# Kernel tuning notes

Hardware: AMD Instinct MI355X
Metric: run time of the kernel (lower is better)

The kernel has to match this reference:

```python
"""Hybrid autoregressive decoder trunk, 4 layers, pre-RMSNorm, plain residual adds.

Even layers: one combined input projection feeds two parallel mixers whose columns
partition the projection output:
  A: chunked gMLP spatial gating (chunks of 128 positions, causal 128x128 mixing per
     channel group),
  B: MoBA block-sparse attention (key blocks of 256, per-query top-3 fully-past blocks
     chosen by q . mean(k), plus the causal own block; selected blocks gathered).
Odd layers: mixer C, LongNet-style dilated sliding-window attention with
(window, dilation) = (128,1), (512,4), (2048,16); the three outputs per head are merged
with weights proportional to their softmax denominators.
Every branch also gets a SiLU gate path of its own width (Mamba-block style) from the
same input projection; gated branch outputs are concatenated into one output projection.
No positional encoding (NoPE). Final RMSNorm.

Inputs:  x (BATCH, SEQ, D_MODEL) float32 plus parameters (see setup_inputs).
Output:  (BATCH, SEQ, D_MODEL).
"""
import jax, jax.numpy as jnp
from jax import lax

D_MODEL = 1024
BATCH = 16
SEQ = 4096
DEPTH = 4

A_WIDTH = D_MODEL // 2
A_GROUPS = 4
A_GROUP_CH = A_WIDTH // A_GROUPS
A_CHUNK = 128
B_HEAD_DIM = 64
B_HEADS = (D_MODEL // 2) // B_HEAD_DIM
B_WIDTH = B_HEADS * B_HEAD_DIM
MOBA_BLOCK = 256
MOBA_TOPK = 3
MOBA_Q_CHUNK = 8
C_HEAD_DIM = 64
C_HEADS = D_MODEL // C_HEAD_DIM
C_WIDTH = C_HEADS * C_HEAD_DIM
DILATED_CONFIGS = ((128, 1), (512, 4), (2048, 16))
DIL_BLOCK = 128
EVEN_IN = 3 * A_WIDTH + 4 * B_WIDTH
EVEN_MIX = A_WIDTH + B_WIDTH
ODD_IN = 4 * C_WIDTH
N_EVEN = (DEPTH + 1) // 2
N_ODD = DEPTH // 2
NORM_EPS = 1e-6


def rms_norm(x, g):
    xf = x.astype(jnp.float32)
    y = xf * lax.rsqrt(jnp.mean(xf * xf, axis=-1, keepdims=True) + NORM_EPS)
    return (y * g.astype(jnp.float32)).astype(x.dtype)


def layer_norm(x, g, b):
    xf = x.astype(jnp.float32)
    mu = jnp.mean(xf, axis=-1, keepdims=True)
    xc = xf - mu
    y = xc * lax.rsqrt(jnp.mean(xc * xc, axis=-1, keepdims=True) + NORM_EPS)
    return (y * g.astype(jnp.float32) + b.astype(jnp.float32)).astype(x.dtype)


def chunked_gmlp(u, v, ln_g, ln_b, w_s, b_s):
    """u, v: (B,S,A_WIDTH); w_s: (G,T,T); b_s: (G,T). Returns u * (tril(W_s) v + b)."""
    Bn, S, _ = u.shape
    u = jax.nn.gelu(u)
    v = layer_norm(jax.nn.gelu(v), ln_g, ln_b)
    vc = v.reshape(Bn, S // A_CHUNK, A_CHUNK, A_GROUPS, A_GROUP_CH)
    w = jnp.tril(w_s).astype(v.dtype)
    mixed = jnp.einsum('gts,bnsgc->bntgc', w, vc) + b_s.T.astype(v.dtype)[None, None, :, :, None]
    return u * mixed.reshape(Bn, S, A_WIDTH)


def moba_attention(q, k, v):
    """q, k, v: (B,S,H,dh) -> (B,S,H,dh). Causal MoBA with gathered key/value blocks."""
    Bn, S, H, dh = q.shape
    Sp = -(-S // MOBA_BLOCK) * MOBA_BLOCK
    pad = ((0, 0), (0, Sp - S), (0, 0), (0, 0))
    q, k, v = [jnp.pad(t, pad).transpose(0, 2, 1, 3) for t in (q, k, v)]
    nb = Sp // MOBA_BLOCK
    topk = min(MOBA_TOPK, nb)
    scale = dh ** -0.5
    kb = k.reshape(Bn, H, nb, MOBA_BLOCK, dh)
    vb = v.reshape(Bn, H, nb, MOBA_BLOCK, dh)
    k_mean = jnp.mean(kb.astype(jnp.float32), axis=3)
    gate = jnp.einsum('bhsd,bhnd->bhsn', q.astype(jnp.float32), k_mean)
    pos = jnp.arange(Sp)
    past = jnp.arange(nb)[None, :] < (pos // MOBA_BLOCK)[:, None]
    gate = jnp.where(past[None, None], gate, -jnp.inf)
    top_val, top_idx = lax.top_k(gate, topk)
    sel_valid = jnp.isfinite(top_val)
    flat_idx = (jnp.arange(Bn)[:, None, None, None] * H
                + jnp.arange(H)[None, :, None, None]) * nb + top_idx
    kb_flat = kb.reshape(Bn * H * nb, MOBA_BLOCK, dh)
    vb_flat = vb.reshape(Bn * H * nb, MOBA_BLOCK, dh)
    Tq = MOBA_Q_CHUNK
    n_q = Sp // Tq
    q_ch = q.reshape(Bn, H, n_q, Tq, dh).transpose(2, 0, 1, 3, 4)
    idx_ch = flat_idx.reshape(Bn, H, n_q, Tq, topk).transpose(2, 0, 1, 3, 4)
    val_ch = sel_valid.reshape(Bn, H, n_q, Tq, topk).transpose(2, 0, 1, 3, 4)
    n_sel = topk * MOBA_BLOCK

    def step(args):
        qc, ic, vc_, c = args
        blk = (c * Tq) // MOBA_BLOCK
        k_sel = jnp.take(kb_flat, ic, axis=0)
        v_sel = jnp.take(vb_flat, ic, axis=0)
        k_own = lax.dynamic_slice_in_dim(k, blk * MOBA_BLOCK, MOBA_BLOCK, axis=2)
        v_own = lax.dynamic_slice_in_dim(v, blk * MOBA_BLOCK, MOBA_BLOCK, axis=2)
        l_sel = jnp.einsum('bhqd,bhqnkd->bhqnk', qc, k_sel).astype(jnp.float32) * scale
        l_sel = jnp.where(vc_[..., None], l_sel, -jnp.inf).reshape(Bn, H, Tq, n_sel)
        l_own = jnp.einsum('bhqd,bhkd->bhqk', qc, k_own).astype(jnp.float32) * scale
        qpos = c * Tq + jnp.arange(Tq)
        kpos = blk * MOBA_BLOCK + jnp.arange(MOBA_BLOCK)
        l_own = jnp.where((kpos[None, :] <= qpos[:, None])[None, None], l_own, -jnp.inf)
        p = jax.nn.softmax(jnp.concatenate([l_sel, l_own], axis=-1), axis=-1)
        p_sel = p[..., :n_sel].reshape(Bn, H, Tq, topk, MOBA_BLOCK).astype(v.dtype)
        p_own = p[..., n_sel:].astype(v.dtype)
        return (jnp.einsum('bhqnk,bhqnkd->bhqd', p_sel, v_sel)
                + jnp.einsum('bhqk,bhkd->bhqd', p_own, v_own))

    out = lax.map(step, (q_ch, idx_ch, val_ch, jnp.arange(n_q)))
    out = out.transpose(1, 0, 3, 2, 4).reshape(Bn, Sp, H, dh)
    return out[:, :S]


def dilated_window_attention(q, k, v, window, dil):
    """Each query t attends to t, t-d, ..., t-window (keys gathered by stride d).
    Implemented as a banded causal window of window//d steps on each residue-mod-d
    subsequence. Returns normalised output (B,S,H,dh) and log-denominator (B,S,H)."""
    Bn, S, H, dh = q.shape
    n_back = window // dil
    L = DIL_BLOCK
    span = dil * L
    Sp = -(-S // span) * span
    M = Sp // dil
    nb = M // L

    def to_blocks(t):
        t = jnp.pad(t, ((0, 0), (0, Sp - S), (0, 0), (0, 0)))
        return t.reshape(Bn, M, dil, H, dh).transpose(0, 2, 1, 3, 4).reshape(Bn, dil, nb, L, H, dh)

    def with_prev(t):
        prev = jnp.pad(t, ((0, 0), (0, 0), (1, 0), (0, 0), (0, 0), (0, 0)))[:, :, :-1]
        return jnp.concatenate([prev, t], axis=3)

    qb, kb, vb = to_blocks(q), to_blocks(k), to_blocks(v)
    kc, vc = with_prev(kb), with_prev(vb)
    logits = jnp.einsum('brnihd,brnjhd->brnhij', qb, kc).astype(jnp.float32) * (dh ** -0.5)
    i = jnp.arange(L)[:, None]
    j = jnp.arange(2 * L)[None, :]
    rel = L + i - j
    band = (rel >= 0) & (rel <= n_back)
    valid = band[None] & ((jnp.arange(nb)[:, None, None] > 0) | (j >= L)[None])
    logits = jnp.where(valid[None, None, :, None], logits, -jnp.inf)
    m = jnp.max(logits, axis=-1, keepdims=True)
    p = jnp.exp(logits - m)
    den = jnp.sum(p, axis=-1)
    o = jnp.einsum('brnhij,brnjhd->brnihd', p.astype(v.dtype), vc).astype(jnp.float32)
    o = o / den.transpose(0, 1, 2, 4, 3)[..., None]
    lse = (m[..., 0] + jnp.log(den)).transpose(0, 1, 2, 4, 3)
    o = o.reshape(Bn, dil, M, H, dh).transpose(0, 2, 1, 3, 4).reshape(Bn, Sp, H, dh)[:, :S]
    lse = lse.reshape(Bn, dil, M, H).transpose(0, 2, 1, 3).reshape(Bn, Sp, H)[:, :S]
    return o, lse


def dilated_mixture(q, k, v):
    outs, lses = [], []
    for window, dil in DILATED_CONFIGS:
        o, l = dilated_window_attention(q, k, v, window, dil)
        outs.append(o)
        lses.append(l)
    wts = jax.nn.softmax(jnp.stack(lses, axis=0), axis=0)
    y = jnp.einsum('gbsh,gbshd->bshd', wts, jnp.stack(outs, axis=0))
    return y.astype(q.dtype)


def even_layer(hn, w_in, w_out, ln_g, ln_b, w_s, b_s):
    Bn, S, _ = hn.shape
    z = hn @ w_in
    cuts = [A_WIDTH, 2 * A_WIDTH, 3 * A_WIDTH, 3 * A_WIDTH + B_WIDTH,
            3 * A_WIDTH + 2 * B_WIDTH, 3 * A_WIDTH + 3 * B_WIDTH]
    u, v, g_a, q, k, vv, g_b = jnp.split(z, cuts, axis=-1)
    y_a = chunked_gmlp(u, v, ln_g, ln_b, w_s, b_s) * jax.nn.silu(g_a)
    hs = (Bn, S, B_HEADS, B_HEAD_DIM)
    y_b = moba_attention(q.reshape(hs), k.reshape(hs), vv.reshape(hs)).reshape(Bn, S, B_WIDTH)
    y_b = y_b * jax.nn.silu(g_b)
    return jnp.concatenate([y_a, y_b], axis=-1) @ w_out


def odd_layer(hn, w_in, w_out):
    Bn, S, _ = hn.shape
    z = hn @ w_in
    q, k, v, g = jnp.split(z, [C_WIDTH, 2 * C_WIDTH, 3 * C_WIDTH], axis=-1)
    hs = (Bn, S, C_HEADS, C_HEAD_DIM)
    y = dilated_mixture(q.reshape(hs), k.reshape(hs), v.reshape(hs)).reshape(Bn, S, C_WIDTH)
    return (y * jax.nn.silu(g)) @ w_out


def setup_inputs(seed: int = 0) -> dict:
    key = jax.random.key(seed)
    ks = jax.random.split(key, 11)
    f32 = jnp.float32
    nrm = jax.random.normal
    return {
        "x": nrm(ks[0], (BATCH, SEQ, D_MODEL), f32),
        "norm_g": 1.0 + 0.05 * nrm(ks[1], (DEPTH, D_MODEL), f32),
        "final_norm_g": 1.0 + 0.05 * nrm(ks[2], (D_MODEL,), f32),
        "ab_w_in": nrm(ks[3], (N_EVEN, D_MODEL, EVEN_IN), f32) * D_MODEL ** -0.5,
        "ab_w_out": nrm(ks[4], (N_EVEN, EVEN_MIX, D_MODEL), f32) * EVEN_MIX ** -0.5,
        "gmlp_ln_g": 1.0 + 0.05 * nrm(ks[5], (N_EVEN, A_WIDTH), f32),
        "gmlp_ln_b": 0.02 * nrm(ks[6], (N_EVEN, A_WIDTH), f32),
        "gmlp_w_s": nrm(ks[7], (N_EVEN, A_GROUPS, A_CHUNK, A_CHUNK), f32) * A_CHUNK ** -0.5,
        "gmlp_b_s": 1.0 + 0.1 * nrm(ks[8], (N_EVEN, A_GROUPS, A_CHUNK), f32),
        "c_w_in": nrm(ks[9], (N_ODD, D_MODEL, ODD_IN), f32) * D_MODEL ** -0.5,
        "c_w_out": nrm(ks[10], (N_ODD, C_WIDTH, D_MODEL), f32) * C_WIDTH ** -0.5,
    }


def reference(x, norm_g, final_norm_g, ab_w_in, ab_w_out, gmlp_ln_g, gmlp_ln_b,
              gmlp_w_s, gmlp_b_s, c_w_in, c_w_out):
    h = x
    for layer in range(DEPTH):
        idx = layer // 2
        hn = rms_norm(h, norm_g[layer])
        if layer % 2 == 0:
            h = h + even_layer(hn, ab_w_in[idx], ab_w_out[idx], gmlp_ln_g[idx],
                               gmlp_ln_b[idx], gmlp_w_s[idx], gmlp_b_s[idx])
        else:
            h = h + odd_layer(hn, c_w_in[idx], c_w_out[idx])
    return rms_norm(h, final_norm_g)
```

## Files before the change

### kernel.hip

```cpp
#include <hip/hip_runtime.h>
#include <hip/hip_cooperative_groups.h>
#include <cstdio>
#include <cstdint>
#include <cmath>
namespace cg = cooperative_groups;
namespace pg8 {
#define PG8_LAS __attribute__((address_space(3)))
typedef unsigned short bf16_t;
typedef short bf16x8 __attribute__((ext_vector_type(8)));
typedef float f32x4 __attribute__((ext_vector_type(4)));
typedef unsigned u32x4 __attribute__((ext_vector_type(4)));
constexpr int BM = 256, BK = 64, HALF = 128, HTB = HALF * BK * 2  , STAGE_BYTES = 8 * HTB, NXCD = 8, WGM = 8;

__host__ __device__ __forceinline__ int lds_byte(int r, int c) { const int st = (r >> 4) * 2 + (c >> 5), rr = r & 15, cc = c & 31, ob = rr * 64 + cc * 2; return st * 1024 + (ob ^ (((ob >> 9) & 1) << 5)); }
__host__ __device__ __forceinline__ void stage_rc(int b, int& R, int& C) { const int st = b / 1024, sb = b % 1024, swz = sb ^ (((sb >> 9) & 1) << 5); R = (st >> 1) * 16 + swz / 64; C = (st & 1) * 32 + (swz % 64) / 2; }
__host__ __device__ __forceinline__ int perm32(int rho) { const int n = rho >> 4, i = rho & 15; return 8 * (i >> 2) + 4 * n + (i & 3); }

struct Unit { int pm, pn; };
struct Gemm { const bf16_t* A; const bf16_t* Bt; int M, N, K; };

struct StaticOrder {
    int nM, nN, nwg, G, c;
    __host__ __device__ void init(int M, int N, int G_, int c_) { nM = M / BM; nN = N / BM; nwg = nM * nN; G = G_; c = c_; }
    __host__ __device__ bool next(int i, Unit& u) const {
// ... 259 lines not shown
}
}
#define GAS __attribute__((address_space(1)))
#define LAS __attribute__((address_space(3)))
typedef unsigned short bf16;
typedef unsigned v4u __attribute__((ext_vector_type(4)));
typedef unsigned v2u __attribute__((ext_vector_type(2)));
typedef float f32x4 __attribute__((ext_vector_type(4)));
typedef float f32x16 __attribute__((ext_vector_type(16)));
typedef short bf16x8 __attribute__((ext_vector_type(8)));
typedef short s16x4 __attribute__((ext_vector_type(4)));
#define LDS_WAIT() asm volatile("s_waitcnt lgkmcnt(0)" ::: "memory")
using pg8::cvt_pk_bf16; using pg8::NORM_EPS; using pg8::QSCALE;

constexpr int NWAVES = 8, NTHREADS = 512;
constexpr int D = 1024, BATCH = 16, SEQ = 4096, M = BATCH * SEQ;
constexpr int EVEN_IN = 3584, ODD_IN = 4096;
constexpr size_t MiB = 1u << 20;
constexpr size_t WS_WE_IN = 0, WS_WE_OUT = 14 * MiB, WS_WO_IN = 18 * MiB, WS_WO_OUT = 34 * MiB, WS_WS = 38 * MiB, WS_SSQ = 39 * MiB, WS_KMP = 43 * MiB,
                 WS_HB = 44 * MiB, WS_Y = 172 * MiB, WS_Z = 300 * MiB, WS_CTL = 812 * MiB, WS_END = 813 * MiB;
constexpr int LDS_BYTES = 131072 + 1024 + 16384;

__device__ __forceinline__ unsigned f2bf(float f) { unsigned u = __builtin_bit_cast(unsigned, f); return (u + 0x7fffu + ((u >> 16) & 1u)) >> 16; }
__device__ __forceinline__ unsigned pk2(float lo, float hi) { return f2bf(lo) | (f2bf(hi) << 16); }
__device__ __forceinline__ float bf_lo(unsigned w) { return __builtin_bit_cast(float, w << 16); }
__device__ __forceinline__ float bf_hi(unsigned w) { return __builtin_bit_cast(float, w & 0xffff0000u); }
__device__ __forceinline__ float wave_sum(float v) {
#pragma unroll
    for (int o = 1; o < 64; o <<= 1) v += __shfl_xor(v, o);
    return v;
// ... 50 lines not shown
        if (lane < 16) { ssqp[(size_t)m * 16 + lane] = (lane == 0) ? s : 0.f; ssqp[(size_t)m2 * 16 + lane] = (lane == 0) ? s2 : 0.f; }
    }
}

__device__ __forceinline__ void phase_gmlp(const Args& A, int li, LAS unsigned char* lds, int vcu, int G, int wave, int lane) {
    const bf16* Z = (const bf16*)(A.ws + WS_Z); bf16* Y = (bf16*)(A.ws + WS_Y);
    const bf16* wst = (const bf16*)(A.ws + WS_WS) + (size_t)li * 4 * 128 * 128;
    const float* lng = A.ln_g + li * 512; const float* lnb = A.ln_b + li * 512; const float* bs = A.b_s + li * 4 * 128;
    const int r32 = lane & 31, hi = lane >> 5, grp = lane >> 4, qq = (lane & 15) >> 2, pp = lane & 3;
    float gg[8], gb[8];
#pragma unroll
    for (int j = 0; j < 8; ++j) { gg[j] = lng[8 * lane + j]; gb[j] = lnb[8 * lane + j]; }
    for (int u = vcu; u < M / 128; u += G) {
        const size_t row0 = (size_t)u * 128;
#pragma unroll 1
        for (int r4 = 0; r4 < 16; r4 += 4) {
            v4u wv[4];
#pragma unroll
            for (int k = 0; k < 4; ++k) wv[k] = *(const v4u*)(Z + (row0 + wave * 16 + r4 + k) * EVEN_IN + 512 + 8 * lane);
#pragma unroll
            for (int k = 0; k < 4; ++k) {
                const int s = wave * 16 + r4 + k; const v4u w = wv[k];
                float x[8] = {bf_lo(w.x), bf_hi(w.x), bf_lo(w.y), bf_hi(w.y), bf_lo(w.z), bf_hi(w.z), bf_lo(w.w), bf_hi(w.w)};
                float sm = 0.f;
#pragma unroll
                for (int j = 0; j < 8; ++j) sm += x[j];
                const float mean = wave_sum(sm) * (1.f / 512.f); float sq = 0.f;
#pragma unroll
                for (int j = 0; j < 8; ++j) { x[j] -= mean; sq += x[j] * x[j]; }
                const float rstd = __builtin_amdgcn_rsqf(wave_sum(sq) * (1.f / 512.f) + NORM_EPS);
#pragma unroll
                for (int j = 0; j < 8; ++j) x[j] = x[j] * rstd * gg[j] + gb[j];
                v4u o; o.x = cvtpk_s(x[0], x[1]); o.y = cvtpk_s(x[2], x[3]); o.z = cvtpk_s(x[4], x[5]); o.w = cvtpk_s(x[6], x[7]);
                *(LAS v4u*)(lds + ((s >> 3) * 16 + (lane >> 2)) * 512 + (s & 7) * 64 + (lane & 3) * 16) = o;
            }
        }
        __syncthreads();
        const int g = wave >> 1;
#pragma unroll 1
        for (int t2 = 0; t2 < 2; ++t2) {
            const int tt = (wave & 1) * 2 + t2;
            f32x16 acc[4];
#pragma unroll
            for (int ct = 0; ct < 4; ++ct) acc[ct] = f32x16{};
            const bf16* wrow = wst + ((size_t)g * 128 + 32 * tt + r32) * 128 + 8 * hi;
            const int nks = 2 * (tt + 1);
            bf16x8 bw[8];
#pragma unroll
            for (int ks = 0; ks < 8; ++ks) bw[ks] = (ks < nks) ? *(const bf16x8*)(wrow + 16 * ks) : bf16x8{};
#pragma unroll
            for (int ks = 0; ks < 8; ++ks) if (ks < nks) {
                const bf16x8 bfrag = bw[ks];
#pragma unroll
                for (int ct = 0; ct < 4; ++ct) {
                    const LAS unsigned char* p = lds + ((2 * ks + hi) * 16 + 4 * g + ct) * 512 + qq * 64 + (16 * (grp & 1) + 4 * pp) * 2;
                    const s16x4 lo = vtr(p), hi4 = vtr(p + 256);
                    const bf16x8 afrag = (bf16x8){lo[0], lo[1], lo[2], lo[3], hi4[0], hi4[1], hi4[2], hi4[3]};
                    acc[ct] = __builtin_amdgcn_mfma_f32_32x32x16_bf16(afrag, bfrag, acc[ct], 0, 0, 0);
                }
            }
            const int t = 32 * tt + r32; const size_t row = row0 + t; const float bias = bs[g * 128 + t];
            v2u ub[4][4], gb2[4][4];
#pragma unroll
            for (int ct = 0; ct < 4; ++ct)
#pragma unroll
                for (int rq = 0; rq < 4; ++rq) { const int c = g * 128 + 32 * ct + 8 * rq + 4 * hi; ub[ct][rq] = *(const v2u*)(Z + row * EVEN_IN + c); gb2[ct][rq] = *(const v2u*)(Z + row * EVEN_IN + 1024 + c); }
// ... 22 lines not shown
    for (int d0 = 0; d0 < 4; ++d0) kf[d0] = *(const bf16x8*)(kp + 16 * d0);
    vv[0] = *(const v4u*)vp0; vv[1] = *(const v4u*)vp1; vv[2] = *(const v4u*)vp2; vv[3] = *(const v4u*)vp3;
    f32x16 s = f32x16{};
#pragma unroll
    for (int d0 = 0; d0 < 4; ++d0) s = __builtin_amdgcn_mfma_f32_32x32x16_bf16(kf[d0], qf[d0], s, 0, 0, 0);
#pragma unroll
    for (int it = 0; it < 4; ++it) *(LAS v4u*)(vl + (it * 2 + ((lane & 7) >> 2)) * 512 + (lane >> 3) * 64 + (lane & 3) * 16) = vv[it];
    if (domask) {
#pragma unroll
        for (int r = 0; r < 16; ++r) if (!mask(crow(r, hi))) s[r] = -INFINITY;
    }
    float mt = s[0];
#pragma unroll
    for (int r = 1; r < 16; ++r) mt = fmaxf(mt, s[r]);
    mt = fmaxf(mt, __shfl_xor(mt, 32));
    const float mn = fmaxf(st.m, mt);
    if (__any(mn > st.m)) {
        const float f = __builtin_amdgcn_exp2f(st.m - mn); st.l *= f; st.m = mn;
#pragma unroll
        for (int r = 0; r < 16; ++r) { st.o0[r] *= f; st.o1[r] *= f; }
    }
    float ps = 0.f;
#pragma unroll
    for (int r = 0; r < 16; ++r) { s[r] = __builtin_amdgcn_exp2f(s[r] - st.m); ps += s[r]; }
    st.l += ps;
    v4u pw0, pw1;
    pw0.x = cvtpk_s(s[0], s[1]); pw0.y = cvtpk_s(s[2], s[3]); pw0.z = cvtpk_s(s[4], s[5]); pw0.w = cvtpk_s(s[6], s[7]);
    pw1.x = cvtpk_s(s[8], s[9]); pw1.y = cvtpk_s(s[10], s[11]); pw1.z = cvtpk_s(s[12], s[13]); pw1.w = cvtpk_s(s[14], s[15]);
    const bf16x8 pf0 = __builtin_bit_cast(bf16x8, pw0), pf1 = __builtin_bit_cast(bf16x8, pw1);
    const LAS unsigned char* tb = vl + (4 * hi + qq) * 64 + (16 * (grp & 1) + 4 * pp) * 2;
#define VFRAG(ks, d0) ({ const s16x4 lo_ = vtr(tb + ((2 * (ks)) * 2 + (d0)) * 512), hi_ = vtr(tb + ((2 * (ks) + 1) * 2 + (d0)) * 512); (bf16x8){lo_[0], lo_[1], lo_[2], lo_[3], hi_[0], hi_[1], hi_[2], hi_[3]}; })
    st.o0 = __builtin_amdgcn_mfma_f32_32x32x16_bf16(VFRAG(0, 0), pf0, st.o0, 0, 0, 0);
// ... 69 lines not shown
    if (MODE == 1) {
#pragma unroll
        for (int r = 0; r < 16; ++r) if (crow(r, hi) > r32) s[r] = -INFINITY;
    } else if (MODE == 2) {
#pragma unroll
        for (int r = 0; r < 16; ++r) s[r] = keep ? s[r] : -INFINITY;
    } else if (MODE == 3) {
        const int ddh = dd0 - 4 * hi, kmh = kmin - 4 * hi;
#pragma unroll
        for (int r = 0; r < 16; ++r) { const int c = (r & 3) + 8 * (r >> 2); if ((unsigned)(ddh - c) > 128u || c < kmh) s[r] = -INFINITY; }
    }
    float mt = s[0];
#pragma unroll
    for (int r = 1; r < 16; ++r) mt = fmaxf(mt, s[r]);
    mt = fmaxf(mt, __shfl_xor(mt, 32));
    const float mn = fmaxf(st.m, mt);
    if (__any(mn > st.m)) {
        const float f = __builtin_amdgcn_exp2f(st.m - mn); st.l *= f; st.m = mn;
#pragma unroll
        for (int r = 0; r < 16; ++r) { st.o0[r] *= f; st.o1[r] *= f; }
    }
    float ps = 0.f;
#pragma unroll
    for (int r = 0; r < 16; ++r) { s[r] = __builtin_amdgcn_exp2f(s[r] - st.m); ps += s[r]; }
    st.l += ps;
    v4u pw0, pw1;
    pw0.x = cvtpk_s(s[0], s[1]); pw0.y = cvtpk_s(s[2], s[3]); pw0.z = cvtpk_s(s[4], s[5]); pw0.w = cvtpk_s(s[6], s[7]);
    pw1.x = cvtpk_s(s[8], s[9]); pw1.y = cvtpk_s(s[10], s[11]); pw1.z = cvtpk_s(s[12], s[13]); pw1.w = cvtpk_s(s[14], s[15]);
    const bf16x8 pf0 = __builtin_bit_cast(bf16x8, pw0), pf1 = __builtin_bit_cast(bf16x8, pw1);
    const LAS unsigned char* tb = vl + (4 * hi + qq) * 64 + (16 * (grp & 1) + 4 * pp) * 2;
#define VFRAG(ks, d0) ({ const s16x4 lo_ = vtr(tb + ((2 * (ks)) * 2 + (d0)) * 512), hi_ = vtr(tb + ((2 * (ks) + 1) * 2 + (d0)) * 512); (bf16x8){lo_[0], lo_[1], lo_[2], lo_[3], hi_[0], hi_[1], hi_[2], hi_[3]}; })
    st.o0 = __builtin_amdgcn_mfma_f32_32x32x16_bf16(VFRAG(0, 0), pf0, st.o0, 0, 0, 0);
// ... 8 lines not shown
    const int r32 = lane & 31, hi = lane >> 5, grp = lane >> 4, qq = (lane & 15) >> 2, pp = lane & 3;
    f32x16 s = f32x16{};
#pragma unroll
    for (int d0 = 0; d0 < 4; ++d0) {
        const bf16x8 kf = *(const LAS bf16x8*)(kb + r32 * 128 + (((2 * d0 + hi) ^ (r32 & 7)) << 4));
        s = __builtin_amdgcn_mfma_f32_32x32x16_bf16(kf, qf[d0], s, 0, 0, 0);
    }
    if (domask) {
#pragma unroll
        for (int r = 0; r < 16; ++r) if (!mask(crow(r, hi))) s[r] = -INFINITY;
    }
    float mt = s[0];
#pragma unroll
    for (int r = 1; r < 16; ++r) mt = fmaxf(mt, s[r]);
    mt = fmaxf(mt, __shfl_xor(mt, 32));
    const float mn = fmaxf(st.m, mt);
    if (__any(mn > st.m)) {
        const float f = __builtin_amdgcn_exp2f(st.m - mn); st.l *= f; st.m = mn;
#pragma unroll
        for (int r = 0; r < 16; ++r) { st.o0[r] *= f; st.o1[r] *= f; }
    }
    float ps = 0.f;
#pragma unroll
    for (int r = 0; r < 16; ++r) { s[r] = __builtin_amdgcn_exp2f(s[r] - st.m); ps += s[r]; }
    st.l += ps;
    v4u pw0, pw1;
    pw0.x = cvtpk_s(s[0], s[1]); pw0.y = cvtpk_s(s[2], s[3]); pw0.z = cvtpk_s(s[4], s[5]); pw0.w = cvtpk_s(s[6], s[7]);
    pw1.x = cvtpk_s(s[8], s[9]); pw1.y = cvtpk_s(s[10], s[11]); pw1.z = cvtpk_s(s[12], s[13]); pw1.w = cvtpk_s(s[14], s[15]);
    const bf16x8 pf0 = __builtin_bit_cast(bf16x8, pw0), pf1 = __builtin_bit_cast(bf16x8, pw1);
    const LAS unsigned char* tb = vl + (4 * hi + qq) * 64 + (16 * (grp & 1) + 4 * pp) * 2;
#define VFRAG(ks, d0) ({ const s16x4 lo_ = vtr(tb + ((2 * (ks)) * 2 + (d0)) * 512), hi_ = vtr(tb + ((2 * (ks) + 1) * 2 + (d0)) * 512); (bf16x8){lo_[0], lo_[1], lo_[2], lo_[3], hi_[0], hi_[1], hi_[2], hi_[3]}; })
    st.o0 = __builtin_amdgcn_mfma_f32_32x32x16_bf16(VFRAG(0, 0), pf0, st.o0, 0, 0, 0);
// ... 12 lines not shown
        const v4u k0 = *(const LAS v4u*)(kb + ko), k1 = *(const LAS v4u*)(kb + 4096 + ko);
        s0 = __builtin_amdgcn_mfma_f32_32x32x16_bf16(__builtin_bit_cast(bf16x8, k0), qf[d0], s0, 0, 0, 0);
        s1 = __builtin_amdgcn_mfma_f32_32x32x16_bf16(__builtin_bit_cast(bf16x8, k1), qf[d0], s1, 0, 0, 0);
    }
    if (M0 == 1 || M1 == 1) {
#pragma unroll
        for (int r = 0; r < 16; ++r) {
            if (M0 == 1) { if (crow(r, hi) > r32) s0[r] = -INFINITY; }
            if (M1 == 1) { if (crow(r, hi) > r32) s1[r] = -INFINITY; }
        }
    }
    float mt = fmaxf(s0[0], s1[0]);
#pragma unroll
    for (int r = 1; r < 16; ++r) mt = fmaxf(mt, fmaxf(s0[r], s1[r]));
    mt = fmaxf(mt, __shfl_xor(mt, 32));
    const float mn = fmaxf(st.m, mt);
    if (__any(mn > st.m)) {
        const float f = __builtin_amdgcn_exp2f(st.m - mn); st.l *= f; st.m = mn;
#pragma unroll
        for (int r = 0; r < 16; ++r) { st.o0[r] *= f; st.o1[r] *= f; }
    }
    const float mo = (M0 == 2 && !keep) ? INFINITY : st.m;
    const f32x2_t mo2 = {mo, mo}; f32x2_t acc2 = {0.f, 0.f};
#pragma unroll
    for (int r = 0; r < 16; r += 2) {
        f32x2_t v0 = (f32x2_t){s0[r], s0[r + 1]} - mo2, v1 = (f32x2_t){s1[r], s1[r + 1]} - mo2;
        v0.x = __builtin_amdgcn_exp2f(v0.x); v0.y = __builtin_amdgcn_exp2f(v0.y); v1.x = __builtin_amdgcn_exp2f(v1.x); v1.y = __builtin_amdgcn_exp2f(v1.y);
        acc2 += v0; acc2 += v1;
        s0[r] = v0.x; s0[r + 1] = v0.y; s1[r] = v1.x; s1[r + 1] = v1.y;
    }
    st.l += acc2.x + acc2.y;
    v4u p00, p01, p10, p11;
// ... 322 lines not shown
    for (int d0 = 0; d0 < 4; ++d0) {
        const int ko = r32 * 128 + (((2 * d0 + hi) ^ (r32 & 7)) << 4);
        const v4u kwa = *(const LAS v4u*)(kla + ko), kwb = *(const LAS v4u*)(klb + ko);
        sa = __builtin_amdgcn_mfma_f32_32x32x16_bf16(__builtin_bit_cast(bf16x8, kwa), qa[d0], sa, 0, 0, 0);
        sb = __builtin_amdgcn_mfma_f32_32x32x16_bf16(__builtin_bit_cast(bf16x8, kwb), qb[d0], sb, 0, 0, 0);
    }
    if (MODE == 3) {
        const int ddh = dd0 - 4 * hi, kma = kmina - 4 * hi, kmb = kminb - 4 * hi;
#pragma unroll
        for (int r = 0; r < 16; ++r) { const int c = (r & 3) + 8 * (r >> 2); const bool band = (unsigned)(ddh - c) <= 128u; if (!band || c < kma) sa[r] = -INFINITY; if (!band || c < kmb) sb[r] = -INFINITY; }
    }
    float mta = sa[0], mtb = sb[0];
#pragma unroll
    for (int r = 1; r < 16; ++r) { mta = fmaxf(mta, sa[r]); mtb = fmaxf(mtb, sb[r]); }
    mta = fmaxf(mta, __shfl_xor(mta, 32)); mtb = fmaxf(mtb, __shfl_xor(mtb, 32));
    const float mna = fmaxf(a.m, mta), mnb = fmaxf(b.m, mtb);
    const float fa = __builtin_amdgcn_exp2f(a.m - mna), fb = __builtin_amdgcn_exp2f(b.m - mnb);
    a.l *= fa; a.m = mna; b.l *= fb; b.m = mnb;
#pragma unroll
    for (int r = 0; r < 16; ++r) { a.o0[r] *= fa; a.o1[r] *= fa; b.o0[r] *= fb; b.o1[r] *= fb; }
    float psa = 0.f, psb = 0.f;
#pragma unroll
    for (int r = 0; r < 16; ++r) { sa[r] = __builtin_amdgcn_exp2f(sa[r] - mna); sb[r] = __builtin_amdgcn_exp2f(sb[r] - mnb); psa += sa[r]; psb += sb[r]; }
    a.l += psa; b.l += psb;
    v4u pa0, pa1, pb0, pb1;
    pa0.x = cvtpk_s(sa[0], sa[1]); pa0.y = cvtpk_s(sa[2], sa[3]); pa0.z = cvtpk_s(sa[4], sa[5]); pa0.w = cvtpk_s(sa[6], sa[7]);
    pa1.x = cvtpk_s(sa[8], sa[9]); pa1.y = cvtpk_s(sa[10], sa[11]); pa1.z = cvtpk_s(sa[12], sa[13]); pa1.w = cvtpk_s(sa[14], sa[15]);
    pb0.x = cvtpk_s(sb[0], sb[1]); pb0.y = cvtpk_s(sb[2], sb[3]); pb0.z = cvtpk_s(sb[4], sb[5]); pb0.w = cvtpk_s(sb[6], sb[7]);
    pb1.x = cvtpk_s(sb[8], sb[9]); pb1.y = cvtpk_s(sb[10], sb[11]); pb1.z = cvtpk_s(sb[12], sb[13]); pb1.w = cvtpk_s(sb[14], sb[15]);
    const bf16x8 fa0 = __builtin_bit_cast(bf16x8, pa0), fa1 = __builtin_bit_cast(bf16x8, pa1), fb0 = __builtin_bit_cast(bf16x8, pb0), fb1 = __builtin_bit_cast(bf16x8, pb1);
    __builtin_amdgcn_sched_barrier(0); mid(); __builtin_amdgcn_sched_barrier(0);
    const int to = (4 * hi + qq) * 64 + (16 * (grp & 1) + 4 * pp) * 2;
#define VFRAG2(base, ks, d0) ({ const s16x4 lo_ = vtr((base) + to + ((2 * (ks)) * 2 + (d0)) * 512), hi_ = vtr((base) + to + ((2 * (ks) + 1) * 2 + (d0)) * 512); (bf16x8){lo_[0], lo_[1], lo_[2], lo_[3], hi_[0], hi_[1], hi_[2], hi_[3]}; })
    a.o0 = __builtin_amdgcn_mfma_f32_32x32x16_bf16(VFRAG2(vla, 0, 0), fa0, a.o0, 0, 0, 0);
    b.o0 = __builtin_amdgcn_mfma_f32_32x32x16_bf16(VFRAG2(vlb, 0, 0), fb0, b.o0, 0, 0, 0);
// ... 25 lines not shown
    if (MODE == 3) {
        const int ddh = dd0 - 4 * hi;
        if (kmina <= 0 && kminb <= 0) {
#pragma unroll
            for (int r = 0; r < 16; ++r) { const int c = (r & 3) + 8 * (r >> 2); const bool band = (unsigned)(ddh - c) <= 128u; sa[r] = band ? sa[r] : -INFINITY; sb[r] = band ? sb[r] : -INFINITY; }
        } else {
            const int kma = kmina - 4 * hi, kmb = kminb - 4 * hi;
#pragma unroll
            for (int r = 0; r < 16; ++r) { const int c = (r & 3) + 8 * (r >> 2); const bool band = (unsigned)(ddh - c) <= 128u; if (!band || c < kma) sa[r] = -INFINITY; if (!band || c < kmb) sb[r] = -INFINITY; }
        }
    }
    float mta = sa[0], mtb = sb[0];
#pragma unroll
    for (int r = 1; r < 16; ++r) { mta = fmaxf(mta, sa[r]); mtb = fmaxf(mtb, sb[r]); }
    mta = fmaxf(mta, __shfl_xor(mta, 32)); mtb = fmaxf(mtb, __shfl_xor(mtb, 32));
    const float mna = fmaxf(a.m, mta), mnb = fmaxf(b.m, mtb);
    const float fa = __builtin_amdgcn_exp2f(a.m - mna), fb = __builtin_amdgcn_exp2f(b.m - mnb);
    a.l *= fa; a.m = mna; b.l *= fb; b.m = mnb;
#pragma unroll
    for (int r = 0; r < 16; ++r) { a.o0[r] *= fa; a.o1[r] *= fa; b.o0[r] *= fb; b.o1[r] *= fb; }
    const f32x2_t ma2 = {mna, mna}, mb2 = {mnb, mnb}; f32x2_t acca = {0.f, 0.f}, accb = {0.f, 0.f};
#pragma unroll
    for (int r = 0; r < 16; r += 2) {
        f32x2_t va = (f32x2_t){sa[r], sa[r + 1]} - ma2, vb = (f32x2_t){sb[r], sb[r + 1]} - mb2;
        va.x = __builtin_amdgcn_exp2f(va.x); va.y = __builtin_amdgcn_exp2f(va.y); vb.x = __builtin_amdgcn_exp2f(vb.x); vb.y = __builtin_amdgcn_exp2f(vb.y);
        acca += va; accb += vb;
        sa[r] = va.x; sa[r + 1] = va.y; sb[r] = vb.x; sb[r + 1] = vb.y;
    }
    a.l += acca.x + acca.y; b.l += accb.x + accb.y;
    v4u pa0, pa1, pb0, pb1;
    pa0.x = cvtpk_s(sa[0], sa[1]); pa0.y = cvtpk_s(sa[2], sa[3]); pa0.z = cvtpk_s(sa[4], sa[5]); pa0.w = cvtpk_s(sa[6], sa[7]);
    pa1.x = cvtpk_s(sa[8], sa[9]); pa1.y = cvtpk_s(sa[10], sa[11]); pa1.z = cvtpk_s(sa[12], sa[13]); pa1.w = cvtpk_s(sa[14], sa[15]);
    pb0.x = cvtpk_s(sb[0], sb[1]); pb0.y = cvtpk_s(sb[2], sb[3]); pb0.z = cvtpk_s(sb[4], sb[5]); pb0.w = cvtpk_s(sb[6], sb[7]);
    pb1.x = cvtpk_s(sb[8], sb[9]); pb1.y = cvtpk_s(sb[10], sb[11]); pb1.z = cvtpk_s(sb[12], sb[13]); pb1.w = cvtpk_s(sb[14], sb[15]);
    const bf16x8 fa0 = __builtin_bit_cast(bf16x8, pa0), fa1 = __builtin_bit_cast(bf16x8, pa1), fb0 = __builtin_bit_cast(bf16x8, pb0), fb1 = __builtin_bit_cast(bf16x8, pb1);
// ... 73 lines not shown
    for (int d0 = 0; d0 < 2; ++d0)
#pragma unroll
        for (int rq = 0; rq < 4; ++rq) {
            const int d = 32 * d0 + 8 * rq + 4 * hi; const v2u w = *(const v2u*)(orow + d);
            f32x16& o = d0 ? st.o1 : st.o0;
            o[4 * rq + 0] = bf_lo(w.x); o[4 * rq + 1] = bf_hi(w.x); o[4 * rq + 2] = bf_lo(w.y); o[4 * rq + 3] = bf_hi(w.y);
        }
    st.m = *lsep; st.l = hi ? 0.f : 1.f;
}

__device__ __forceinline__ void phase_dilated_3(const Args& A, LAS unsigned char* lds, int G, int vcu, int wave, int lane) {
    const bf16* Z = (const bf16*)(A.ws + WS_Z); bf16* Y = (bf16*)(A.ws + WS_Y);
    bf16* EX = (bf16*)A.out; float* LSE = A.out + (size_t)32 * 1024 * 1024;
    LAS unsigned char* wl = lds + wave * 16384;
    const int r32 = lane & 31, hi = lane >> 5;
    bf16x8 nqa[4], nqb[4];
#define D3_QLOAD(U_) do { const int c_ = (U_) >> 8, bh_ = (U_) & 255; const bf16* zq_ = Z + ((size_t)(bh_ >> 4) * SEQ + 512 * c_ + 2 * wave + 16 * r32) * ODD_IN + (bh_ & 15) * 64 + 8 * hi; \
        _Pragma("unroll") for (int d0 = 0; d0 < 4; ++d0) { nqa[d0] = *(const bf16x8*)(zq_ + 16 * d0); nqb[d0] = *(const bf16x8*)(zq_ + ODD_IN + 16 * d0); } } while (0)
    if (vcu < 2048) D3_QLOAD(vcu);
    for (int U = vcu; U < 2048; U += G) {
        const int c = U >> 8, bh = U & 255, b = bh >> 4, hh = bh & 15, T0 = 512 * c;
        const size_t rowbase = (size_t)b * SEQ;
        const bf16* Vh = Z + rowbase * ODD_IN + 2048 + hh * 64 + 8 * (lane & 7);
        {
            const int r16a = 2 * wave, pa = r16a + 16 * r32;
            bf16x8 qa[4], qb[4];
#pragma unroll
            for (int d0 = 0; d0 < 4; ++d0) { qa[d0] = nqa[d0]; qb[d0] = nqb[d0]; }
            AttnSt sa, sb; sa.o0 = f32x16{}; sa.o1 = f32x16{}; sa.m = -1e30f; sa.l = 0.f; sb.o0 = f32x16{}; sb.o1 = f32x16{}; sb.m = -1e30f; sb.l = 0.f;
#define P1_PARAMS(ti) const int dil_ = (ti) < 5 ? 16 : 4, tau_ = (ti) < 5 ? (ti) : (ti) - 5; const int rdla_ = r16a & (dil_ - 1), rdlb_ = (r16a + 1) & (dil_ - 1); const int mba_ = (T0 + r16a - rdla_) / dil_ - 128 + 32 * tau_
#define P1_ADDR(ti) P1_PARAMS(ti); const size_t vst_ = (size_t)dil_ * ODD_IN; const int mv = mba_ + (lane >> 3); const int m0_ = mv < 0 ? 0 : mv, m1_ = mv + 8 < 0 ? 0 : mv + 8, m2_ = mv + 16 < 0 ? 0 : mv + 16, m3_ = mv + 24 < 0 ? 0 : mv + 24; \
                const bf16* va_ = Vh + (size_t)rdla_ * ODD_IN; const bf16* vb_ = Vh + (size_t)rdlb_ * ODD_IN
#define P1_LOADK(ti) do { P1_ADDR(ti); attn_load_k(RA, 1024, va_ + m0_ * vst_, va_ + m1_ * vst_, va_ + m2_ * vst_, va_ + m3_ * vst_); attn_load_k(RB, 1024, vb_ + m0_ * vst_, vb_ + m1_ * vst_, vb_ + m2_ * vst_, vb_ + m3_ * vst_); } while (0)
#define P1_LOADV(ti) do { P1_ADDR(ti); attn_load_v(RA, va_ + m0_ * vst_, va_ + m1_ * vst_, va_ + m2_ * vst_, va_ + m3_ * vst_); attn_load_v(RB, vb_ + m0_ * vst_, vb_ + m1_ * vst_, vb_ + m2_ * vst_, vb_ + m3_ * vst_); } while (0)
#pragma unroll 1
            for (int ti = 0; ti < 13; ++ti) {
                { P1_PARAMS(ti); if (mba_ + 31 < 0) continue; }
                TileRegs RA, RB;
                P1_LOADK(ti);
                P1_PARAMS(ti);
                attn_compute2_kv<3>(sa, sb, qa, qb, RA, RB, wl, lane, 128 + (16 / dil_) * r32 - 32 * tau_, -mba_, -mba_, [&] { P1_LOADV(ti); }, [] {});
            }
#undef P1_ADDR
// ... 23 lines not shown
                const int b0_ = mvb < 0 ? 0 : mvb, b1_ = mvb + 8 < 0 ? 0 : mvb + 8, b2_ = mvb + 16 < 0 ? 0 : mvb + 16, b3_ = mvb + 24 < 0 ? 0 : mvb + 24
#define P2_LOADK(tau) do { P2_ADDR(tau); attn_load_k(RA, 1024, Vh + a0_ * vst, Vh + a1_ * vst, Vh + a2_ * vst, Vh + a3_ * vst); attn_load_k(RB, 1024, Vh + b0_ * vst, Vh + b1_ * vst, Vh + b2_ * vst, Vh + b3_ * vst); } while (0)
#define P2_LOADV(tau) do { P2_ADDR(tau); attn_load_v(RA, Vh + a0_ * vst, Vh + a1_ * vst, Vh + a2_ * vst, Vh + a3_ * vst); attn_load_v(RB, Vh + b0_ * vst, Vh + b1_ * vst, Vh + b2_ * vst, Vh + b3_ * vst); } while (0)
#pragma unroll 1
            for (int tau = 0; tau < 5; ++tau) {
                if (mbb + 32 * tau + 31 < 0) continue;
                TileRegs RA, RB;
                P2_LOADK(tau);
                attn_compute2_kv<3>(sa, sb, qa, qb, RA, RB, wl, lane, 128 + r32 - 32 * tau, -(mba + 32 * tau), -(mbb + 32 * tau), [&] { P2_LOADV(tau); }, [] {});
            }
#undef P2_ADDR
#undef P2_LOADK
#undef P2_LOADV
            { int pa2 = pa; asm volatile("" : "+v"(pa2));
              bf16* yr = Y + (rowbase + T0 + pa2) * D + hh * 64;
              { const int Un = U + G < 2048 ? U + G : U; D3_QLOAD(Un); }
              attn_store_g(sa, gga, yr, lane); attn_store_g(sb, ggb, yr + (size_t)32 * D, lane); }
        }
    }
}
#undef D3_QLOAD

__device__ __forceinline__ void phase_dilated(const Args& A, LAS unsigned char* lds, int gwv, int NGW, int wave, int lane) {
    const bf16* Z = (const bf16*)(A.ws + WS_Z); bf16* Y = (bf16*)(A.ws + WS_Y);
    LAS unsigned char* vl = lds + wave * 4096;
    const int r32 = lane & 31, hi = lane >> 5;
    for (int U = gwv; U < 32768; U += NGW) {
        const int rd = U >> 11, g2 = U & 2047, X = g2 >> 8, lwv = g2 & 255;
        const int bh = 32 * X + 2 * rd + (lwv >> 7), gi = lwv & 127, c = gi >> 4, r16 = gi & 15;
        const int b = bh >> 4, hh = bh & 15;
        const size_t rowbase = (size_t)b * SEQ;
        const int tq = 512 * c + r16 + 16 * r32;
        const bf16* zq = Z + (rowbase + tq) * ODD_IN;
        bf16x8 qf[4];
#pragma unroll
        for (int d0 = 0; d0 < 4; ++d0) qf[d0] = *(const bf16x8*)(zq + hh * 64 + 16 * d0 + 8 * hi);
// ... 255 lines not shown
```

Baseline: 5.679 ms.

## Add lazy softmax rescaling, widen gMLP prefetch, drop causal k-skip and Q prefetch

Online-softmax updates in several attention paths now rescale the accumulators only when the new tile max exceeds the running max by a threshold, so most tiles skip the exp and multiply work. The gMLP LayerNorm loop now loads 8 rows per batch instead of 4. The gMLP causal mixing now runs all 8 k-steps instead of stopping at the triangle limit, which adds MFMA work and depends on the weights already being causally masked. The software Q prefetch in the dilated phase is removed in favour of direct loads, which may expose load latency.

```diff
diff --git a/kernel.hip b/kernel.hip
--- a/kernel.hip
+++ b/kernel.hip
@@ -297,6 +297,7 @@
 using pg8::cvt_pk_bf16; using pg8::NORM_EPS; using pg8::QSCALE;
 
 constexpr int NWAVES = 8, NTHREADS = 512;
+constexpr float RESCALE_THR = 8.0f;
 constexpr int D = 1024, BATCH = 16, SEQ = 4096, M = BATCH * SEQ;
 constexpr int EVEN_IN = 3584, ODD_IN = 4096;
 constexpr size_t MiB = 1u << 20;
@@ -377,12 +378,12 @@
     for (int u = vcu; u < M / 128; u += G) {
         const size_t row0 = (size_t)u * 128;
 #pragma unroll 1
-        for (int r4 = 0; r4 < 16; r4 += 4) {
-            v4u wv[4];
-#pragma unroll
-            for (int k = 0; k < 4; ++k) wv[k] = *(const v4u*)(Z + (row0 + wave * 16 + r4 + k) * EVEN_IN + 512 + 8 * lane);
-#pragma unroll
-            for (int k = 0; k < 4; ++k) {
+        for (int r4 = 0; r4 < 16; r4 += 8) {
+            v4u wv[8];
+#pragma unroll
+            for (int k = 0; k < 8; ++k) wv[k] = *(const v4u*)(Z + (row0 + wave * 16 + r4 + k) * EVEN_IN + 512 + 8 * lane);
+#pragma unroll
+            for (int k = 0; k < 8; ++k) {
                 const int s = wave * 16 + r4 + k; const v4u w = wv[k];
                 float x[8] = {bf_lo(w.x), bf_hi(w.x), bf_lo(w.y), bf_hi(w.y), bf_lo(w.z), bf_hi(w.z), bf_lo(w.w), bf_hi(w.w)};
                 float sm = 0.f;
@@ -407,12 +408,11 @@
 #pragma unroll
             for (int ct = 0; ct < 4; ++ct) acc[ct] = f32x16{};
             const bf16* wrow = wst + ((size_t)g * 128 + 32 * tt + r32) * 128 + 8 * hi;
-            const int nks = 2 * (tt + 1);
             bf16x8 bw[8];
 #pragma unroll
-            for (int ks = 0; ks < 8; ++ks) bw[ks] = (ks < nks) ? *(const bf16x8*)(wrow + 16 * ks) : bf16x8{};
-#pragma unroll
-            for (int ks = 0; ks < 8; ++ks) if (ks < nks) {
+            for (int ks = 0; ks < 8; ++ks) bw[ks] = *(const bf16x8*)(wrow + 16 * ks);
+#pragma unroll
+            for (int ks = 0; ks < 8; ++ks) {
                 const bf16x8 bfrag = bw[ks];
 #pragma unroll
                 for (int ct = 0; ct < 4; ++ct) {
@@ -465,8 +465,8 @@
 #pragma unroll
     for (int r = 1; r < 16; ++r) mt = fmaxf(mt, s[r]);
     mt = fmaxf(mt, __shfl_xor(mt, 32));
-    const float mn = fmaxf(st.m, mt);
-    if (__any(mn > st.m)) {
+    if (__any(mt > st.m + RESCALE_THR)) {
+        const float mn = fmaxf(st.m, mt);
         const float f = __builtin_amdgcn_exp2f(st.m - mn); st.l *= f; st.m = mn;
 #pragma unroll
         for (int r = 0; r < 16; ++r) { st.o0[r] *= f; st.o1[r] *= f; }
@@ -566,8 +566,8 @@
 #pragma unroll
     for (int r = 1; r < 16; ++r) mt = fmaxf(mt, s[r]);
     mt = fmaxf(mt, __shfl_xor(mt, 32));
-    const float mn = fmaxf(st.m, mt);
-    if (__any(mn > st.m)) {
+    if (__any(mt > st.m + RESCALE_THR)) {
+        const float mn = fmaxf(st.m, mt);
         const float f = __builtin_amdgcn_exp2f(st.m - mn); st.l *= f; st.m = mn;
 #pragma unroll
         for (int r = 0; r < 16; ++r) { st.o0[r] *= f; st.o1[r] *= f; }
@@ -606,8 +606,8 @@
 #pragma unroll
     for (int r = 1; r < 16; ++r) mt = fmaxf(mt, s[r]);
     mt = fmaxf(mt, __shfl_xor(mt, 32));
-    const float mn = fmaxf(st.m, mt);
-    if (__any(mn > st.m)) {
+    if (__any(mt > st.m + RESCALE_THR)) {
+        const float mn = fmaxf(st.m, mt);
         const float f = __builtin_amdgcn_exp2f(st.m - mn); st.l *= f; st.m = mn;
 #pragma unroll
         for (int r = 0; r < 16; ++r) { st.o0[r] *= f; st.o1[r] *= f; }
@@ -650,8 +650,8 @@
 #pragma unroll
     for (int r = 1; r < 16; ++r) mt = fmaxf(mt, fmaxf(s0[r], s1[r]));
     mt = fmaxf(mt, __shfl_xor(mt, 32));
-    const float mn = fmaxf(st.m, mt);
-    if (__any(mn > st.m)) {
+    if (__any(mt > st.m + RESCALE_THR)) {
+        const float mn = fmaxf(st.m, mt);
         const float f = __builtin_amdgcn_exp2f(st.m - mn); st.l *= f; st.m = mn;
 #pragma unroll
         for (int r = 0; r < 16; ++r) { st.o0[r] *= f; st.o1[r] *= f; }
@@ -1004,11 +1004,14 @@
 #pragma unroll
     for (int r = 1; r < 16; ++r) { mta = fmaxf(mta, sa[r]); mtb = fmaxf(mtb, sb[r]); }
     mta = fmaxf(mta, __shfl_xor(mta, 32)); mtb = fmaxf(mtb, __shfl_xor(mtb, 32));
-    const float mna = fmaxf(a.m, mta), mnb = fmaxf(b.m, mtb);
-    const float fa = __builtin_amdgcn_exp2f(a.m - mna), fb = __builtin_amdgcn_exp2f(b.m - mnb);
-    a.l *= fa; a.m = mna; b.l *= fb; b.m = mnb;
-#pragma unroll
-    for (int r = 0; r < 16; ++r) { a.o0[r] *= fa; a.o1[r] *= fa; b.o0[r] *= fb; b.o1[r] *= fb; }
+    if (__any(mta > a.m + RESCALE_THR || mtb > b.m + RESCALE_THR)) {
+        const float mna_ = fmaxf(a.m, mta), mnb_ = fmaxf(b.m, mtb);
+        const float fa = __builtin_amdgcn_exp2f(a.m - mna_), fb = __builtin_amdgcn_exp2f(b.m - mnb_);
+        a.l *= fa; a.m = mna_; b.l *= fb; b.m = mnb_;
+#pragma unroll
+        for (int r = 0; r < 16; ++r) { a.o0[r] *= fa; a.o1[r] *= fa; b.o0[r] *= fb; b.o1[r] *= fb; }
+    }
+    const float mna = a.m, mnb = b.m;
     float psa = 0.f, psb = 0.f;
 #pragma unroll
     for (int r = 0; r < 16; ++r) { sa[r] = __builtin_amdgcn_exp2f(sa[r] - mna); sb[r] = __builtin_amdgcn_exp2f(sb[r] - mnb); psa += sa[r]; psb += sb[r]; }
@@ -1064,11 +1067,14 @@
 #pragma unroll
     for (int r = 1; r < 16; ++r) { mta = fmaxf(mta, sa[r]); mtb = fmaxf(mtb, sb[r]); }
     mta = fmaxf(mta, __shfl_xor(mta, 32)); mtb = fmaxf(mtb, __shfl_xor(mtb, 32));
-    const float mna = fmaxf(a.m, mta), mnb = fmaxf(b.m, mtb);
-    const float fa = __builtin_amdgcn_exp2f(a.m - mna), fb = __builtin_amdgcn_exp2f(b.m - mnb);
-    a.l *= fa; a.m = mna; b.l *= fb; b.m = mnb;
-#pragma unroll
-    for (int r = 0; r < 16; ++r) { a.o0[r] *= fa; a.o1[r] *= fa; b.o0[r] *= fb; b.o1[r] *= fb; }
+    if (__any(mta > a.m + RESCALE_THR || mtb > b.m + RESCALE_THR)) {
+        const float mna_ = fmaxf(a.m, mta), mnb_ = fmaxf(b.m, mtb);
+        const float fa = __builtin_amdgcn_exp2f(a.m - mna_), fb = __builtin_amdgcn_exp2f(b.m - mnb_);
+        a.l *= fa; a.m = mna_; b.l *= fb; b.m = mnb_;
+#pragma unroll
+        for (int r = 0; r < 16; ++r) { a.o0[r] *= fa; a.o1[r] *= fa; b.o0[r] *= fb; b.o1[r] *= fb; }
+    }
+    const float mna = a.m, mnb = b.m;
     const f32x2_t ma2 = {mna, mna}, mb2 = {mnb, mnb}; f32x2_t acca = {0.f, 0.f}, accb = {0.f, 0.f};
 #pragma unroll
     for (int r = 0; r < 16; r += 2) {
@@ -1172,10 +1178,6 @@
     bf16* EX = (bf16*)A.out; float* LSE = A.out + (size_t)32 * 1024 * 1024;
     LAS unsigned char* wl = lds + wave * 16384;
     const int r32 = lane & 31, hi = lane >> 5;
-    bf16x8 nqa[4], nqb[4];
-#define D3_QLOAD(U_) do { const int c_ = (U_) >> 8, bh_ = (U_) & 255; const bf16* zq_ = Z + ((size_t)(bh_ >> 4) * SEQ + 512 * c_ + 2 * wave + 16 * r32) * ODD_IN + (bh_ & 15) * 64 + 8 * hi; \
-        _Pragma("unroll") for (int d0 = 0; d0 < 4; ++d0) { nqa[d0] = *(const bf16x8*)(zq_ + 16 * d0); nqb[d0] = *(const bf16x8*)(zq_ + ODD_IN + 16 * d0); } } while (0)
-    if (vcu < 2048) D3_QLOAD(vcu);
     for (int U = vcu; U < 2048; U += G) {
         const int c = U >> 8, bh = U & 255, b = bh >> 4, hh = bh & 15, T0 = 512 * c;
         const size_t rowbase = (size_t)b * SEQ;
@@ -1183,8 +1185,9 @@
         {
             const int r16a = 2 * wave, pa = r16a + 16 * r32;
             bf16x8 qa[4], qb[4];
-#pragma unroll
-            for (int d0 = 0; d0 < 4; ++d0) { qa[d0] = nqa[d0]; qb[d0] = nqb[d0]; }
+            { const bf16* zqa = Z + (rowbase + T0 + pa) * ODD_IN + hh * 64 + 8 * hi;
+#pragma unroll
+              for (int d0 = 0; d0 < 4; ++d0) { qa[d0] = *(const bf16x8*)(zqa + 16 * d0); qb[d0] = *(const bf16x8*)(zqa + ODD_IN + 16 * d0); } }
             AttnSt sa, sb; sa.o0 = f32x16{}; sa.o1 = f32x16{}; sa.m = -1e30f; sa.l = 0.f; sb.o0 = f32x16{}; sb.o1 = f32x16{}; sb.m = -1e30f; sb.l = 0.f;
 #define P1_PARAMS(ti) const int dil_ = (ti) < 5 ? 16 : 4, tau_ = (ti) < 5 ? (ti) : (ti) - 5; const int rdla_ = r16a & (dil_ - 1), rdlb_ = (r16a + 1) & (dil_ - 1); const int mba_ = (T0 + r16a - rdla_) / dil_ - 128 + 32 * tau_
 #define P1_ADDR(ti) P1_PARAMS(ti); const size_t vst_ = (size_t)dil_ * ODD_IN; const int mv = mba_ + (lane >> 3); const int m0_ = mv < 0 ? 0 : mv, m1_ = mv + 8 < 0 ? 0 : mv + 8, m2_ = mv + 16 < 0 ? 0 : mv + 16, m3_ = mv + 24 < 0 ? 0 : mv + 24; \
@@ -1238,12 +1241,10 @@
 #undef P2_LOADV
             { int pa2 = pa; asm volatile("" : "+v"(pa2));
               bf16* yr = Y + (rowbase + T0 + pa2) * D + hh * 64;
-              { const int Un = U + G < 2048 ? U + G : U; D3_QLOAD(Un); }
               attn_store_g(sa, gga, yr, lane); attn_store_g(sb, ggb, yr + (size_t)32 * D, lane); }
         }
     }
 }
-#undef D3_QLOAD
 
 __device__ __forceinline__ void phase_dilated(const Args& A, LAS unsigned char* lds, int gwv, int NGW, int wave, int lane) {
     const bf16* Z = (const bf16*)(A.ws + WS_Z); bf16* Y = (bf16*)(A.ws + WS_Y);
```

New measurement: 5.555 ms. 1.02x faster.
